# Kernel optimization log

Measured on AMD Instinct MI355X. Metric: run time of the kernel, lower is better.

Reference implementation:

```python
import jax, jax.numpy as jnp
from jax import lax

D_MODEL = 1024
BATCH = 8
SEQ = 2048
DEPTH = 2
DEC_BATCH = 128
DEC_SEQ = 1
PAST_LEN = 16384

D_POOL = D_MODEL // 2
POOL_WINDOWS = (2, 4, 8, 16)
POOL_GROUPS = len(POOL_WINDOWS)
POOL_GW = D_POOL // POOL_GROUPS
POOL_STATE = max(POOL_WINDOWS) - 1
D_RNN = D_MODEL
RNN_HEADS = 8
RNN_HD = D_RNN // RNN_HEADS
CONV_WIDTH = 4
LRU_C = 8.0
D_CHUNK = D_MODEL // 2
CHUNK = 128
CHUNK_GROUPS = 4
CHUNK_GW = D_CHUNK // CHUNK_GROUPS
N_BRANCH = 3
D_FF = 3 * D_MODEL
FFN_CONV = 3
EPS = 1e-6
IN_COLS = D_POOL + 2 * D_RNN + 2 * D_CHUNK + N_BRANCH * D_MODEL
IN_SPLITS = (D_POOL, D_POOL + D_RNN, D_POOL + 2 * D_RNN, D_POOL + 2 * D_RNN + 2 * D_CHUNK)


def rmsnorm(x, g):
    xf = x.astype(jnp.float32)
    y = xf * lax.rsqrt(jnp.mean(xf * xf, axis=-1, keepdims=True) + EPS)
    return (y * g.astype(jnp.float32)).astype(x.dtype)


def causal_dwconv(x_ext, w, b):
    c = x_ext.shape[-1]
    y = lax.conv_general_dilated(x_ext, w[:, None, :].astype(x_ext.dtype), window_strides=(1,),
                                 padding='VALID', dimension_numbers=('NWC', 'WIO', 'NWC'),
                                 feature_group_count=c)
    return y + b


def multiscale_pool(a_ext, pos, pool_w, pool_scale):
    bn, length, _ = a_ext.shape
    t = length - POOL_STATE
    af = a_ext.astype(jnp.float32)
    cs = jnp.concatenate([jnp.zeros((bn, 1, D_POOL), jnp.float32), jnp.cumsum(af, axis=1)], axis=1)
    hi = cs[:, POOL_STATE + 1:]
    lo = jnp.concatenate([cs[:, POOL_STATE + 1 - w: POOL_STATE + 1 - w + t, g * POOL_GW:(g + 1) * POOL_GW]
                          for g, w in enumerate(POOL_WINDOWS)], axis=-1)
    win = jnp.repeat(jnp.array(POOL_WINDOWS, jnp.int32), POOL_GW)
    cnt = jnp.minimum(pos[:, None] + 1, win[None, :]).astype(jnp.float32)
    d = (hi - lo) / cnt - af[:, POOL_STATE:]
    d = d.reshape(bn, t, POOL_GROUPS, POOL_GW)
    y = jnp.einsum('btgi,gij->btgj', d, pool_w.astype(jnp.float32)).reshape(bn, t, D_POOL)
    return (y * pool_scale.astype(jnp.float32)).astype(a_ext.dtype)


def block_diag(x, w, b):
    xh = x.reshape(*x.shape[:-1], RNN_HEADS, RNN_HD)
    return jnp.einsum('bthi,hij->bthj', xh, w).reshape(x.shape) + b


def _lin_combine(left, right):
    a_l, b_l = left
    a_r, b_r = right
    return a_l * a_r, a_r * b_l + b_r


def rg_lru(xc, h0, wa, ba, wx, bx, lam):
    r = jax.nn.sigmoid(block_diag(xc, wa, ba).astype(jnp.float32))
    i = jax.nn.sigmoid(block_diag(xc, wx, bx).astype(jnp.float32))
    log_a = -LRU_C * r * jax.nn.softplus(-lam.astype(jnp.float32))
    a = jnp.exp(log_a)
    b = jnp.sqrt(-jnp.expm1(2.0 * log_a)) * (i * xc.astype(jnp.float32))
    b = b.at[:, 0].add(a[:, 0] * h0.astype(jnp.float32))
    _, h = lax.associative_scan(_lin_combine, (a, b), axis=1)
    return h.astype(xc.dtype), h[:, -1].astype(xc.dtype)


def chunk_mlp(uv, vnorm_g, ws, bs):
    u, v = jnp.split(uv, 2, axis=-1)
    v = rmsnorm(v, vnorm_g)
    bn, t, _ = v.shape
    n_chunks = -(-t // CHUNK)
    tp = n_chunks * CHUNK
    vp = jnp.pad(v, ((0, 0), (0, tp - t), (0, 0))).reshape(bn, n_chunks, CHUNK, CHUNK_GROUPS, CHUNK_GW)
    mask = jnp.tril(jnp.ones((CHUNK, CHUNK), dtype=bool))
    ws_c = jnp.where(mask[None], ws, 0)
    mix = jnp.einsum('gij,bcjgd->bcigd', ws_c, vp) + jnp.swapaxes(bs, 0, 1)[:, :, None]
    mix = mix.reshape(bn, tp, D_CHUNK)[:, :t]
    return u * mix, v


def conv_ffn(xn, prefix, wg, wu, cw, cb, wd):
    g_pre = xn @ wg
    ext = jnp.concatenate([prefix.astype(g_pre.dtype), g_pre], axis=1)
    h = jax.nn.gelu(causal_dwconv(ext, cw, cb)) * (xn @ wu)
    return h @ wd, ext[:, -(FFN_CONV - 1):]


def decoder_layer(x, pos, pool_prefix, rconv_prefix, h0, ffn_prefix, lp):
    xn = rmsnorm(x, lp['norm1_g'])
    z = xn @ lp['w_in']
    a_in, b_x, b_gate, c_uv, gates = jnp.split(z, IN_SPLITS, axis=-1)
    a_ext = jnp.concatenate([pool_prefix.astype(a_in.dtype), a_in], axis=1)
    ya = multiscale_pool(a_ext, pos, lp['pool_w'], lp['pool_scale'])
    b_ext = jnp.concatenate([rconv_prefix.astype(b_x.dtype), b_x], axis=1)
    bc = causal_dwconv(b_ext, lp['rnn_conv_w'], lp['rnn_conv_b'])
    h, h_last = rg_lru(bc, h0, lp['lru_wa'], lp['lru_ba'], lp['lru_wx'], lp['lru_bx'], lp['lru_lambda'])
    yb = jax.nn.gelu(b_gate) * h
    yc, v_rows = chunk_mlp(jax.nn.gelu(c_uv), lp['chunk_vnorm_g'], lp['chunk_ws'], lp['chunk_bs'])
    ga, gb, gc = jnp.split(jax.nn.sigmoid(gates), N_BRANCH, axis=-1)
    merged = ga * (ya @ lp['w_pa']) + gb * (yb @ lp['w_pb']) + gc * (yc @ lp['w_pc'])
    x = x + merged @ lp['w_o']
    f, ffn_state = conv_ffn(rmsnorm(x, lp['norm2_g']), ffn_prefix, lp['ffn_wg'], lp['ffn_wu'],
                            lp['ffn_conv_w'], lp['ffn_conv_b'], lp['ffn_wd'])
    x = x + f
    return x, a_ext[:, -POOL_STATE:], b_ext[:, -(CONV_WIDTH - 1):], h_last, ffn_state, v_rows


def setup_inputs(seed: int = 0) -> dict:
    key = jax.random.key(seed)
    ks = jax.random.split(key, 40)
    f32 = jnp.float32

    def nrm(k, shape, scale):
        return jax.random.normal(k, shape, f32) * scale

    u = jax.random.uniform(ks[16], (DEPTH, D_RNN), f32, minval=0.9, maxval=0.999)
    s = u ** (1.0 / LRU_C)
    lam = jnp.log(s) - jnp.log1p(-s)
    return {
        'x_prompt': nrm(ks[0], (BATCH, SEQ, D_MODEL), 1.0),
        'x_sample': nrm(ks[1], (DEC_BATCH, DEC_SEQ, D_MODEL), 1.0),
        'state_pool': nrm(ks[2], (DEPTH, DEC_BATCH, POOL_STATE, D_POOL), 1.0),
        'state_rnn_conv': nrm(ks[3], (DEPTH, DEC_BATCH, CONV_WIDTH - 1, D_RNN), 1.0),
        'state_rnn_h': nrm(ks[4], (DEPTH, DEC_BATCH, D_RNN), 0.5),
        'state_ffn_conv': nrm(ks[5], (DEPTH, DEC_BATCH, FFN_CONV - 1, D_FF), 1.0),
        'norm1_g': 1.0 + nrm(ks[6], (DEPTH, D_MODEL), 0.05),
        'w_in': nrm(ks[7], (DEPTH, D_MODEL, IN_COLS), D_MODEL ** -0.5),
        'pool_w': nrm(ks[8], (DEPTH, POOL_GROUPS, POOL_GW, POOL_GW), POOL_GW ** -0.5),
        'pool_scale': 1.0 + nrm(ks[9], (DEPTH, D_POOL), 0.05),
        'rnn_conv_w': nrm(ks[10], (DEPTH, CONV_WIDTH, D_RNN), CONV_WIDTH ** -0.5),
        'rnn_conv_b': nrm(ks[11], (DEPTH, D_RNN), 0.01),
        'lru_wa': nrm(ks[12], (DEPTH, RNN_HEADS, RNN_HD, RNN_HD), RNN_HD ** -0.5),
        'lru_ba': nrm(ks[13], (DEPTH, D_RNN), 0.01),
        'lru_wx': nrm(ks[14], (DEPTH, RNN_HEADS, RNN_HD, RNN_HD), RNN_HD ** -0.5),
        'lru_bx': nrm(ks[15], (DEPTH, D_RNN), 0.01),
        'lru_lambda': lam,
        'chunk_vnorm_g': 1.0 + nrm(ks[17], (DEPTH, D_CHUNK), 0.05),
        'chunk_ws': nrm(ks[18], (DEPTH, CHUNK_GROUPS, CHUNK, CHUNK), CHUNK ** -0.5),
        'chunk_bs': 1.0 + nrm(ks[19], (DEPTH, CHUNK_GROUPS, CHUNK), 0.01),
        'w_pa': nrm(ks[20], (DEPTH, D_POOL, D_MODEL), D_POOL ** -0.5),
        'w_pb': nrm(ks[21], (DEPTH, D_RNN, D_MODEL), D_RNN ** -0.5),
        'w_pc': nrm(ks[22], (DEPTH, D_CHUNK, D_MODEL), D_CHUNK ** -0.5),
        'w_o': nrm(ks[23], (DEPTH, D_MODEL, D_MODEL), D_MODEL ** -0.5),
        'norm2_g': 1.0 + nrm(ks[24], (DEPTH, D_MODEL), 0.05),
        'ffn_wg': nrm(ks[25], (DEPTH, D_MODEL, D_FF), D_MODEL ** -0.5),
        'ffn_wu': nrm(ks[26], (DEPTH, D_MODEL, D_FF), D_MODEL ** -0.5),
        'ffn_conv_w': nrm(ks[27], (DEPTH, FFN_CONV, D_FF), FFN_CONV ** -0.5),
        'ffn_conv_b': nrm(ks[28], (DEPTH, D_FF), 0.01),
        'ffn_wd': nrm(ks[29], (DEPTH, D_FF, D_MODEL), D_FF ** -0.5),
        'final_norm_g': 1.0 + nrm(ks[30], (D_MODEL,), 0.05),
    }


def reference(x_prompt, x_sample, state_pool, state_rnn_conv, state_rnn_h, state_ffn_conv,
              norm1_g, w_in, pool_w, pool_scale, rnn_conv_w, rnn_conv_b, lru_wa, lru_ba, lru_wx, lru_bx,
              lru_lambda, chunk_vnorm_g, chunk_ws, chunk_bs, w_pa, w_pb, w_pc, w_o, norm2_g,
              ffn_wg, ffn_wu, ffn_conv_w, ffn_conv_b, ffn_wd, final_norm_g):
    bp, tp = x_prompt.shape[0], x_prompt.shape[1]
    ts = x_sample.shape[1]
    pos_p = jnp.arange(tp, dtype=jnp.int32)
    pos_s = PAST_LEN + jnp.arange(ts, dtype=jnp.int32)
    dt = x_prompt.dtype
    xp, xs = x_prompt, x_sample
    pool_p, pool_s, rc_p, rc_s, h_p, h_s, ff_p, ff_s, cv_s = [], [], [], [], [], [], [], [], []
    for l in range(DEPTH):
        lp = {'norm1_g': norm1_g[l], 'w_in': w_in[l], 'pool_w': pool_w[l], 'pool_scale': pool_scale[l],
              'rnn_conv_w': rnn_conv_w[l], 'rnn_conv_b': rnn_conv_b[l], 'lru_wa': lru_wa[l],
              'lru_ba': lru_ba[l], 'lru_wx': lru_wx[l], 'lru_bx': lru_bx[l], 'lru_lambda': lru_lambda[l],
              'chunk_vnorm_g': chunk_vnorm_g[l], 'chunk_ws': chunk_ws[l], 'chunk_bs': chunk_bs[l],
              'w_pa': w_pa[l], 'w_pb': w_pb[l], 'w_pc': w_pc[l], 'w_o': w_o[l], 'norm2_g': norm2_g[l],
              'ffn_wg': ffn_wg[l], 'ffn_wu': ffn_wu[l], 'ffn_conv_w': ffn_conv_w[l],
              'ffn_conv_b': ffn_conv_b[l], 'ffn_wd': ffn_wd[l]}
        xp, a1, b1, c1, d1, _ = decoder_layer(
            xp, pos_p, jnp.zeros((bp, POOL_STATE, D_POOL), dt), jnp.zeros((bp, CONV_WIDTH - 1, D_RNN), dt),
            jnp.zeros((bp, D_RNN), dt), jnp.zeros((bp, FFN_CONV - 1, D_FF), dt), lp)
        xs, a2, b2, c2, d2, v2 = decoder_layer(
            xs, pos_s, state_pool[l], state_rnn_conv[l], state_rnn_h[l], state_ffn_conv[l], lp)
        pool_p.append(a1); pool_s.append(a2)
        rc_p.append(b1); rc_s.append(b2)
        h_p.append(c1); h_s.append(c2)
        ff_p.append(d1); ff_s.append(d2)
        cv_s.append(v2)
    y_prompt = rmsnorm(xp, final_norm_g)
    y_sample = rmsnorm(xs, final_norm_g)
    return (y_prompt, y_sample,
            jnp.stack(pool_p), jnp.stack(pool_s),
            jnp.stack(rc_p), jnp.stack(rc_s),
            jnp.stack(h_p), jnp.stack(h_s),
            jnp.stack(ff_p), jnp.stack(ff_s),
            jnp.stack(cv_s))
```

## Files before the change

### kernel.hip

```cpp
#include <hip/hip_runtime.h>
#include <hip/hip_cooperative_groups.h>
#include <cstdio>
#include <cstdint>
namespace cg = cooperative_groups;

#define LAS __attribute__((address_space(3)))
typedef unsigned short bf16_t;
typedef short bf16x8 __attribute__((ext_vector_type(8)));
typedef float f32x4 __attribute__((ext_vector_type(4)));
typedef float f32x2 __attribute__((ext_vector_type(2)));
typedef unsigned u32x4 __attribute__((ext_vector_type(4)));
typedef unsigned u32x2 __attribute__((ext_vector_type(2)));

constexpr int DM = 1024, NB = 8, SEQ = 2048, MPR = NB * SEQ, NS = 128, MROWS = MPR + NS, MPAD = 16640, NTM = MPAD / 256;
constexpr int DPOOL = 512, DRNN = 1024, DCH = 512, DFF = 3072, INCOLS = 6656, ZC = 3584;
constexpr int NLAYER = 2, PH_PER_LAYER = 13, NPH = NLAYER * PH_PER_LAYER + 1;
constexpr size_t O_Y = 0;
constexpr size_t O_POOL_P = (size_t)MROWS * DM;
constexpr size_t O_POOL_S = O_POOL_P + (size_t)2 * NB * 15 * DPOOL;
constexpr size_t O_RC_P = O_POOL_S + (size_t)2 * NS * 15 * DPOOL;
constexpr size_t O_RC_S = O_RC_P + (size_t)2 * NB * 3 * DRNN;
constexpr size_t O_H_P = O_RC_S + (size_t)2 * NS * 3 * DRNN;
constexpr size_t O_H_S = O_H_P + (size_t)2 * NB * DRNN;
constexpr size_t O_FF_P = O_H_S + (size_t)2 * NS * DRNN;
constexpr size_t O_FF_S = O_FF_P + (size_t)2 * NB * 2 * DFF;
constexpr size_t O_CV_S = O_FF_S + (size_t)2 * NS * 2 * DFF;
constexpr size_t UE = (size_t)MPAD * 512, UB = UE * 2;
constexpr size_t WS_BAR = 16384;
constexpr size_t WS_SP = 4096;
constexpr size_t WS_XN = 1u << 20;
constexpr size_t WS_Z = WS_XN + 2 * UB;
constexpr size_t WS_Y = WS_Z + 7 * UB;
constexpr size_t WS_W = WS_Y + 4 * UB;
constexpr size_t WS_H = WS_Z + 6 * UB;
constexpr size_t W_IN = 0;
constexpr size_t W_PA = W_IN + (size_t)INCOLS * DM;
constexpr size_t W_PB = W_PA + (size_t)DM * DPOOL;
constexpr size_t W_PC = W_PB + (size_t)DM * DRNN;
constexpr size_t W_O = W_PC + (size_t)DM * DCH;
constexpr size_t W_G = W_O + (size_t)DM * DM;
constexpr size_t W_U = W_G + (size_t)DFF * DM;
constexpr size_t W_D = W_U + (size_t)DFF * DM;
constexpr size_t W_RI = W_D + (size_t)DM * DFF;
constexpr size_t W_END = W_RI + (size_t)8 * 256 * 256;
constexpr size_t WS_END = WS_W + W_END * 2;
static_assert(WS_END <= (256u << 20), "workspace");
static_assert(WS_H + 6 * UB <= WS_W + (W_G)*2, "h overlay must not reach wg/wu/wd");
constexpr int LDS_BYTES = 131072 + 2048;
#ifndef REPMASK
#define REPMASK 0u
#endif
#ifndef EXTRA_SYNCS
#define EXTRA_SYNCS 0
#endif

struct Params { const float* in[31]; float* out; unsigned char* ws; int ph_lo, ph_hi; };

__device__ __forceinline__ int tidx_of(int wvid) { unsigned z = 0u; asm volatile("" : "+v"(z));
    return wvid * 64 + (int)__builtin_amdgcn_mbcnt_hi(~0u, __builtin_amdgcn_mbcnt_lo(~0u, z)); }
#define TIDX tidx_of(wvid)
__device__ __forceinline__ float bf_lo(unsigned w) { return __builtin_bit_cast(float, w << 16); }
__device__ __forceinline__ float bf_hi(unsigned w) { return __builtin_bit_cast(float, w & 0xffff0000u); }
__device__ __forceinline__ float bf2f(bf16_t b) { return __builtin_bit_cast(float, (unsigned)b << 16); }
typedef __bf16 bf16x2_t __attribute__((ext_vector_type(2)));
__device__ __forceinline__ unsigned pk2(float lo, float hi) { f32x2 v = {lo, hi}; bf16x2_t b = __builtin_convertvector(v, bf16x2_t); return __builtin_bit_cast(unsigned, b); }
__device__ __forceinline__ bf16_t f2bf(float f) { return (bf16_t)(pk2(f, 0.f) & 0xffffu); }
struct F8 { f32x4 a, b; };
__device__ __forceinline__ F8 unpack8(u32x4 w) { F8 r; r.a[0] = bf_lo(w.x); r.a[1] = bf_hi(w.x); r.a[2] = bf_lo(w.y); r.a[3] = bf_hi(w.y); r.b[0] = bf_lo(w.z); r.b[1] = bf_hi(w.z); r.b[2] = bf_lo(w.w); r.b[3] = bf_hi(w.w); return r; }
__device__ __forceinline__ u32x4 pack8(f32x4 a, f32x4 b) { u32x4 w; w.x = pk2(a[0], a[1]); w.y = pk2(a[2], a[3]); w.z = pk2(b[0], b[1]); w.w = pk2(b[2], b[3]); return w; }
__device__ __forceinline__ float gelu_t(float x) {
    const float u = 0.7978845608f * (x + 0.044715f * x * x * x);
    const float e = __builtin_amdgcn_exp2f(-2.885390082f * u);
    return x * __builtin_amdgcn_rcpf(1.f + e);
}
__device__ __forceinline__ f32x4 gelu4(f32x4 v) { f32x4 r; r[0] = gelu_t(v[0]); r[1] = gelu_t(v[1]); r[2] = gelu_t(v[2]); r[3] = gelu_t(v[3]); return r; }
__device__ __forceinline__ float sigm(float x) { return __builtin_amdgcn_rcpf(1.f + __builtin_amdgcn_exp2f(-1.442695041f * x)); }
__device__ __forceinline__ f32x4 sigm4(f32x4 v) { f32x4 r; r[0] = sigm(v[0]); r[1] = sigm(v[1]); r[2] = sigm(v[2]); r[3] = sigm(v[3]); return r; }
__device__ __forceinline__ float wave_sum(float v) {
#pragma unroll
    for (int o = 1; o < 64; o <<= 1) v += __shfl_xor(v, o);
    return v;
// ... 232 lines not shown
    }
};
struct EpiP {
    static constexpr bool PERM = true;
    const bf16_t* G; bf16_t* M; int goff; int first;
    __device__ __forceinline__ void operator()(EPI_ARGS) const {
#pragma unroll
        for (int ai = 0; ai < 2; ++ai)
#pragma unroll
            for (int bj = 0; bj < 2; ++bj) {
                const int c = u.pn * 256 + bj * 128 + wc * 32 + 8 * fq;
                u32x4 gw[4], ow[4];
#pragma unroll
                for (int m = 0; m < 4; ++m) { const int row = u.pm * 256 + ai * 128 + wr * 64 + m * 16 + fr;
                    gw[m] = *(const u32x4*)(G + (size_t)row * 3072 + goff + c);
                    if (!first) ow[m] = *(const u32x4*)(M + (size_t)row * DM + c); }
#pragma unroll
                for (int m = 0; m < 4; ++m) { const int row = u.pm * 256 + ai * 128 + wr * 64 + m * 16 + fr;
                    const F8 gt = unpack8(gw[m]);
                    f32x4 o0 = gt.a * acc[ai][bj][m][0], o1 = gt.b * acc[ai][bj][m][1];
                    if (!first) { const F8 old = unpack8(ow[m]); o0 += old.a; o1 += old.b; }
                    *(u32x4*)(M + (size_t)row * DM + c) = pack8(o0, o1); }
                asm volatile("" ::: "memory");
            }
    }
    __device__ __forceinline__ void sample(int row, int col, f32x4 v) const {
        const u32x2 g = *(const u32x2*)(G + (size_t)row * 3072 + goff + col); u32x2* mp = (u32x2*)(M + (size_t)row * DM + col);
        f32x4 o = (f32x4){bf_lo(g.x) * v[0], bf_hi(g.x) * v[1], bf_lo(g.y) * v[2], bf_hi(g.y) * v[3]};
        if (!first) { const u32x2 old = *mp; o += (f32x4){bf_lo(old.x), bf_hi(old.x), bf_lo(old.y), bf_hi(old.y)}; }
        u32x2 w; w.x = pk2(o[0], o[1]); w.y = pk2(o[2], o[3]); *mp = w;
    }
};
struct EpiX {
    static constexpr bool PERM = false;
    const float* xin_p; const float* xin_s; float* xout;
    __device__ __forceinline__ void operator()(EPI_ARGS) const {
#pragma unroll
        for (int ai = 0; ai < 2; ++ai)
#pragma unroll
            for (int mp = 0; mp < 2; ++mp) {
                f32x4 xv[2][2][2];
#pragma unroll
                for (int mm = 0; mm < 2; ++mm) { const int row = u.pm * 256 + ai * 128 + wr * 64 + (2 * mp + mm) * 16 + fr; const float* src = xin_p + (size_t)row * DM;
#pragma unroll
                    for (int bj = 0; bj < 2; ++bj)
#pragma unroll
                        for (int n = 0; n < 2; ++n) xv[mm][bj][n] = *(const f32x4*)(src + u.pn * 256 + bj * 128 + wc * 32 + 16 * n + 4 * fq); }
#pragma unroll
                for (int mm = 0; mm < 2; ++mm) { const int row = u.pm * 256 + ai * 128 + wr * 64 + (2 * mp + mm) * 16 + fr; float* dst = xout + (size_t)row * DM;
#pragma unroll
                    for (int bj = 0; bj < 2; ++bj)
#pragma unroll
                        for (int n = 0; n < 2; ++n) *(f32x4*)(dst + u.pn * 256 + bj * 128 + wc * 32 + 16 * n + 4 * fq) = xv[mm][bj][n] + acc[ai][bj][2 * mp + mm][n]; }
                asm volatile("" ::: "memory");
            }
    }
    __device__ __forceinline__ void sample(int row, int col, f32x4 v) const {
        *(f32x4*)(xout + (size_t)row * DM + col) = *(const f32x4*)(xin_s + (size_t)(row - MPR) * DM + col) + v;
    }
};
struct EpiGpre {
    static constexpr bool PERM = true;
    bf16_t* GP; float* out; int l;
    __device__ __forceinline__ void operator()(EPI_ARGS) const {
        const bool st = ((u.pm & 7) == 7) || u.pm == 64;
#pragma unroll
        for (int ai = 0; ai < 2; ++ai)
#pragma unroll
            for (int m = 0; m < 4; ++m) {
                const int row = u.pm * 256 + ai * 128 + wr * 64 + m * 16 + fr;
#pragma unroll
                for (int bj = 0; bj < 2; ++bj) {
                    const f32x4 v0 = acc[ai][bj][m][0], v1 = acc[ai][bj][m][1];
                    const int c = u.pn * 256 + bj * 128 + wc * 32 + 8 * fq;
                    if (st) {
                        float* o = nullptr;
                        if (row < MPR) { const int t = row & 2047, b = row >> 11; if (t >= 2046) o = out + O_FF_P + ((size_t)(l * NB + b) * 2 + (t - 2046)) * DFF + c; }
                        else if (row < MROWS) { const int s = row - MPR; o = out + O_FF_S + ((size_t)(l * NS + s) * 2 + 1) * DFF + c; }
                        if (o) { *(f32x4*)o = v0; *(f32x4*)(o + 4) = v1; }
                    }
                    *(u32x4*)(GP + (size_t)row * 3072 + c) = pack8(v0, v1);
                    asm volatile("" ::: "memory");
                }
            }
    }
    __device__ __forceinline__ void sample(int row, int col, f32x4 v) const {
        *(f32x4*)(out + O_FF_S + ((size_t)(l * NS + (row - MPR)) * 2 + 1) * DFF + col) = v;
        u32x2 w; w.x = pk2(v[0], v[1]); w.y = pk2(v[2], v[3]); *(u32x2*)(GP + (size_t)row * 3072 + col) = w;
// ... 88 lines not shown
#pragma unroll
            for (int k2 = 1; k2 < 8; ++k2) v2 += part[(k2 * 8 + kw) * 64 + lane];
            E.sample2(row, h * 128 + cc + 4 * fq, v, v2);
        } else E.sample(row, n0 + 4 * fq, v);
        __syncthreads();
    }
}


__device__ __forceinline__ void transpose_item(const float* W, int K, int N, bf16_t* WT, LAS float* scr, int item, int lane) {
    const int nblk = N / 32, kb = item / nblk, nb = item % nblk, k0 = 64 * kb, n0 = 32 * nb;
    float tv[32];
#pragma unroll
    for (int i = 0; i < 32; ++i) tv[i] = W[(size_t)(k0 + 2 * i + (lane >> 5)) * N + n0 + (lane & 31)];
#pragma unroll
    for (int i = 0; i < 32; ++i) scr[(2 * i + (lane >> 5)) * 33 + (lane & 31)] = tv[i];
    asm volatile("s_waitcnt lgkmcnt(0)" ::: "memory");
    const int c = lane & 7;
#pragma unroll
    for (int j = 0; j < 4; ++j) { const int n = (lane >> 3) + 8 * j; const LAS float* s = scr + (8 * c) * 33 + n;
        u32x4 o; o.x = pk2(s[0 * 33], s[1 * 33]); o.y = pk2(s[2 * 33], s[3 * 33]); o.z = pk2(s[4 * 33], s[5 * 33]); o.w = pk2(s[6 * 33], s[7 * 33]);
        *(u32x4*)(WT + (size_t)(n0 + n) * K + k0 + 8 * c) = o; }
    asm volatile("s_waitcnt lgkmcnt(0)" ::: "memory");
}
__device__ __forceinline__ void rms_row_bf16(const float* xrow, const float* g, bf16_t* orow, int lane) {
    const f32x4* xr = (const f32x4*)xrow + lane; f32x4 v[4]; float s = 0.f;
#pragma unroll
    for (int j = 0; j < 4; ++j) { v[j] = xr[64 * j]; s += (v[j][0] * v[j][0] + v[j][1] * v[j][1]) + (v[j][2] * v[j][2] + v[j][3] * v[j][3]); }
    const float rstd = rsqrtf(wave_sum(s) * (1.f / DM) + 1e-6f);
    const f32x4* gr = (const f32x4*)g + lane; u32x2* o8 = (u32x2*)orow + lane;
#pragma unroll
    for (int j = 0; j < 4; ++j) { const f32x4 o = v[j] * rstd * gr[64 * j]; u32x2 w; w.x = pk2(o[0], o[1]); w.y = pk2(o[2], o[3]); o8[64 * j] = w; }
}
__device__ __forceinline__ void rms_rows(const float* xp, const float* xs, const float* g, bf16_t* XN, int gw, int ngw, int lane) {
    for (int row = gw; row < MPAD; row += ngw) {
        if (row < MROWS) rms_row_bf16(row < MPR ? xp + (size_t)row * DM : xs + (size_t)(row - MPR) * DM, g, XN + (size_t)row * DM, lane);
        else { u32x2* o8 = (u32x2*)(XN + (size_t)row * DM) + lane; u32x2 z; z.x = 0u; z.y = 0u;
#pragma unroll
            for (int j = 0; j < 4; ++j) o8[64 * j] = z; }
    }
}

__device__ __forceinline__ void phase_prep(const Params& p, int l, LAS unsigned char* lds, const float* xp, const float* xs, int bid, int G, const int wvid) {
    int tid = TIDX; asm volatile("" : "+v"(tid));
    const int wave = tid >> 6, lane = tid & 63;
    const int gw = bid * 8 + wave, ngw = G * 8;
    bf16_t* W = (bf16_t*)(p.ws + WS_W);
    LAS float* scr = (LAS float*)(lds + wave * 8448);
    const float* w_in = p.in[7] + (size_t)l * DM * INCOLS; const float* w_pb = p.in[21] + (size_t)l * DRNN * DM; const float* w_pc = p.in[22] + (size_t)l * DCH * DM;
    const float* w_o = p.in[23] + (size_t)l * DM * DM; const float* wg = p.in[25] + (size_t)l * DM * DFF; const float* wu = p.in[26] + (size_t)l * DM * DFF; const float* wd = p.in[29] + (size_t)l * DFF * DM;
    constexpr int I_IN = (DM / 64) * (INCOLS / 32), I_PB = (DRNN / 64) * (DM / 32), I_PC = (DCH / 64) * (DM / 32), I_O = (DM / 64) * (DM / 32), I_G = (DM / 64) * (DFF / 32), I_D = (DFF / 64) * (DM / 32);
    constexpr int NITEMS = I_IN + I_PB + I_PC + I_O + 2 * I_G + I_D;
    for (int it = gw; it < NITEMS; it += ngw) {
        int r = it;
        if (r < I_IN) { transpose_item(w_in, DM, INCOLS, W + W_IN, scr, r, lane); continue; } r -= I_IN;
        if (r < I_PB) { transpose_item(w_pb, DRNN, DM, W + W_PB, scr, r, lane); continue; } r -= I_PB;
        if (r < I_PC) { transpose_item(w_pc, DCH, DM, W + W_PC, scr, r, lane); continue; } r -= I_PC;
        if (r < I_O) { transpose_item(w_o, DM, DM, W + W_O, scr, r, lane); continue; } r -= I_O;
        if (r < I_G) { transpose_item(wg, DM, DFF, W + W_G, scr, r, lane); continue; } r -= I_G;
        if (r < I_G) { transpose_item(wu, DM, DFF, W + W_U, scr, r, lane); continue; } r -= I_G;
        transpose_item(wd, DFF, DM, W + W_D, scr, r, lane);
    }
    const int gt = bid * 512 + tid, ngt = G * 512;
    { const float* pw = p.in[8] + (size_t)l * 4 * 128 * 128; const float* ps = p.in[9] + (size_t)l * DPOOL; const float* w_pa = p.in[20] + (size_t)l * DPOOL * DM;
      for (int idx = gt; idx < DPOOL * (DM / 4); idx += ngt) { const int n = (idx & 255) * 4, kp = idx >> 8, g = kp >> 7;
          const float* pr = pw + (size_t)kp * 128; const float* sr = ps + g * 128; const float* wr_ = w_pa + (size_t)g * 128 * DM + n; f32x4 s4 = (f32x4){0.f, 0.f, 0.f, 0.f};
#pragma unroll 16
          for (int j = 0; j < 128; ++j) s4 += (pr[j] * sr[j]) * *(const f32x4*)(wr_ + (size_t)j * DM);
          W[W_PA + (size_t)n * DPOOL + kp] = f2bf(s4[0]); W[W_PA + (size_t)(n + 1) * DPOOL + kp] = f2bf(s4[1]);
          W[W_PA + (size_t)(n + 2) * DPOOL + kp] = f2bf(s4[2]); W[W_PA + (size_t)(n + 3) * DPOOL + kp] = f2bf(s4[3]); } }
    { const float* wa = p.in[12] + (size_t)l * 8 * 128 * 128; const float* wx = p.in[14] + (size_t)l * 8 * 128 * 128;
      for (int idx = gt; idx < 8 * 256 * 256; idx += ngt) { const int k = idx & 255, n = (idx >> 8) & 255, h = idx >> 16; float v = 0.f;
          if ((k >> 7) == (h & 1)) v = (n < 128 ? wa : wx)[((size_t)h * 128 + (k & 127)) * 128 + (n & 127)];
          W[W_RI + idx] = f2bf(v); } }
    if (gt < DRNN) { const float y = __expf(-p.in[16][(size_t)l * DRNN + gt]);
        const float lp = y < 0.05f ? y * (1.f - y * (0.5f - y * (0.33333334f - y * (0.25f - y * 0.2f)))) : __logf(1.f + y);
        ((float*)(p.ws + WS_SP))[gt] = -8.f * lp; }
    rms_rows(xp, xs, p.in[6] + (size_t)l * DM, (bf16_t*)(p.ws + WS_XN), gw, ngw, lane);
}

__device__ __forceinline__ void phase_mix(const Params& p, int l, LAS unsigned char* lds, int bid, int G, const int wvid) {
    int tid = TIDX; asm volatile("" : "+v"(tid));
    const int wave = tid >> 6, lane = tid & 63;
    const bf16_t* Za = (const bf16_t*)(p.ws + WS_Z); const bf16_t* Zbx = Za + UE; const bf16_t* Zgu = Za + 5 * UE; const bf16_t* Zgv = Za + 6 * UE;
    bf16_t* Y0 = (bf16_t*)(p.ws + WS_Y); bf16_t* Yd = Y0 + 2 * UE; bf16_t* Yc = Y0 + 3 * UE;
    const float* vg = p.in[17] + (size_t)l * DCH; const float* cws = p.in[18] + (size_t)l * 4 * 128 * 128; const float* cbs = p.in[19] + (size_t)l * 4 * 128;
    if (bid < 128) {
        const int r0 = bid * 128;
        LAS float* rstd = (LAS float*)lds; LAS bf16_t* VT = (LAS bf16_t*)(lds + 1024);
        { const int j = tid >> 2, q = tid & 3; const u32x4* src = (const u32x4*)(Zgv + (size_t)(r0 + j) * DCH + q * 128); float s = 0.f;
#pragma unroll
          for (int i = 0; i < 16; ++i) { const F8 v = unpack8(src[i]); s += (v.a[0] * v.a[0] + v.a[1] * v.a[1]) + (v.a[2] * v.a[2] + v.a[3] * v.a[3]) + (v.b[0] * v.b[0] + v.b[1] * v.b[1]) + (v.b[2] * v.b[2] + v.b[3] * v.b[3]); }
          s += __shfl_xor(s, 1); s += __shfl_xor(s, 2);
          if (q == 0) rstd[j] = rsqrtf(s * (1.f / DCH) + 1e-6f); }
        __syncthreads();
        const int fr = lane & 15, fq = lane >> 4;
        for (int g = 0; g < 4; ++g) {
            { const int j = tid >> 2, q = tid & 3; const float rs = rstd[j];
              const u32x4* src = (const u32x4*)(Zgv + (size_t)(r0 + j) * DCH + g * 128 + q * 32); const float* gg = vg + g * 128 + q * 32;
#pragma unroll
              for (int i = 0; i < 4; ++i) { const F8 v = unpack8(src[i]); const f32x4 g0 = *(const f32x4*)(gg + 8 * i), g1 = *(const f32x4*)(gg + 8 * i + 4);
                  const int d = q * 32 + 8 * i;
#pragma unroll
                  for (int e = 0; e < 4; ++e) { VT[(d + e) * 136 + j] = f2bf(v.a[e] * rs * g0[e]); VT[(d + 4 + e) * 136 + j] = f2bf(v.b[e] * rs * g1[e]); } } }
            __syncthreads();
            const int i = 16 * wave + fr; bf16x8 af[4];
#pragma unroll
            for (int ks = 0; ks < 4; ++ks) { const int k0 = 32 * ks + 8 * fq; const float* wrow = cws + ((size_t)g * 128 + i) * 128 + k0;
                const f32x4 a0 = *(const f32x4*)wrow, a1 = *(const f32x4*)(wrow + 4); u32x4 w;
                w.x = pk2(k0 + 0 <= i ? a0[0] : 0.f, k0 + 1 <= i ? a0[1] : 0.f); w.y = pk2(k0 + 2 <= i ? a0[2] : 0.f, k0 + 3 <= i ? a0[3] : 0.f);
                w.z = pk2(k0 + 4 <= i ? a1[0] : 0.f, k0 + 5 <= i ? a1[1] : 0.f); w.w = pk2(k0 + 6 <= i ? a1[2] : 0.f, k0 + 7 <= i ? a1[3] : 0.f);
// ... 97 lines not shown
        __syncthreads();
        { float carry = 0.f;
          for (int k = 0; k < sg; ++k) carry = sPg[k * 32 + ch] * carry + sHg[k * 32 + ch];
#pragma unroll
          for (int k = 0; k < 8; ++k) { const int o = (sg * 8 + k) * 32 + ch; sC[o] = carry; carry = sP[o] * carry + sH[o]; }
          if (sg == 15) p.out[O_H_P + ((size_t)l * NB + b) * DRNN + c0 + ch] = carry; }
        __syncthreads();
        { const int o = seg * 32 + lg * 8; h0 = *(LAS f32x4*)(sC + o); h1 = *(LAS f32x4*)(sC + o + 4); }
#pragma unroll
        for (int t = 0; t < 16; ++t) { const F8 la = unpack8(*(const u32x4*)(LA + base + (size_t)t * DRNN)), bv = unpack8(*(const u32x4*)(BV + base + (size_t)t * DRNN)), gt = unpack8(*(const u32x4*)(GB + base + (size_t)t * DRNN));
            f32x4 a0, a1;
#pragma unroll
            for (int e = 0; e < 4; ++e) { a0[e] = __builtin_amdgcn_exp2f(1.442695041f * la.a[e]); a1[e] = __builtin_amdgcn_exp2f(1.442695041f * la.b[e]); }
            h0 = a0 * h0 + bv.a; h1 = a1 * h1 + bv.b;
            *(u32x4*)(Y0 + base + (size_t)t * DRNN) = pack8(gt.a * h0, gt.b * h1); }
        __syncthreads();
    }
    { const float* hin = p.in[4] + (size_t)l * NS * DRNN; float* oh = p.out + O_H_S + (size_t)l * NS * DRNN;
      for (int idx = bid * 512 + tid; idx < NS * DRNN; idx += G * 512) { const size_t off = (size_t)MPR * DRNN + idx;
          const float a = __expf(bf2f(LA[off])), h = a * hin[idx] + bf2f(BV[off]); oh[idx] = h; Y0[off] = f2bf(bf2f(GB[off]) * h); } }
}

__device__ __forceinline__ void phase_merge(const Params& p, int bid, int NG, const int wvid) {
    const bf16_t* G = (const bf16_t*)(p.ws + WS_Z); bf16_t* XN = (bf16_t*)(p.ws + WS_XN);
    int tid = TIDX; asm volatile("" : "+v"(tid));
    for (int idx = bid * 512 + tid; idx < MPAD * 128; idx += NG * 512) { const int row = idx >> 7, c = (idx & 127) * 8;
        const bf16_t* gr = G + (size_t)row * 3072 + c; const F8 a = unpack8(*(const u32x4*)gr), b = unpack8(*(const u32x4*)(gr + 1024)), d = unpack8(*(const u32x4*)(gr + 2048));
        *(u32x4*)(XN + (size_t)row * DM + c) = pack8(a.a + b.a + d.a, a.b + b.b + d.b); }
}

__device__ __forceinline__ void phase_final(const Params& p, int bid, int G, const int wvid) {
    int tid = TIDX; asm volatile("" : "+v"(tid));
    const int wave = tid >> 6, lane = tid & 63; const float* g = p.in[30];
    for (int row = bid * 8 + wave; row < MROWS; row += G * 8) {
        f32x4* xr = (f32x4*)(p.out + (size_t)row * DM) + lane; f32x4 v[4]; float s = 0.f;
#pragma unroll
        for (int j = 0; j < 4; ++j) { v[j] = xr[64 * j]; s += (v[j][0] * v[j][0] + v[j][1] * v[j][1]) + (v[j][2] * v[j][2] + v[j][3] * v[j][3]); }
        const float rstd = rsqrtf(wave_sum(s) * (1.f / DM) + 1e-6f); const f32x4* gr = (const f32x4*)g + lane;
#pragma unroll
        for (int j = 0; j < 4; ++j) xr[64 * j] = v[j] * rstd * gr[64 * j];
    }
}


#define XB_TMO      128
#define XB_XCNT(j)  (256  + 64 * (j))
#define XB_XSUB(j)  (1280 + 64 * (j))
#define XB_XGEN(j)  (2304 + 64 * (j))
#define XB_TOP      3328
#define XB_TOPGEN   3392
#define XCD_BAR_WORDS 3456
#define XB_SPIN_CAP (1u << 18)
__device__ __forceinline__ unsigned xb_ld(unsigned* p)              { return __hip_atomic_load(p, __ATOMIC_RELAXED, __HIP_MEMORY_SCOPE_AGENT); }
__device__ __forceinline__ unsigned xb_add(unsigned* p, unsigned v) { return __hip_atomic_fetch_add(p, v, __ATOMIC_RELAXED, __HIP_MEMORY_SCOPE_AGENT); }
__device__ __forceinline__ unsigned xb_xcc_id() { return (unsigned)__builtin_amdgcn_s_getreg((3 << 11) | 20) & 0xFu; }
#define XB_SPIN(cond, bar) do { unsigned _sp = 0; while (cond) { __builtin_amdgcn_s_sleep(1); \
    if ((++_sp & 255u) == 0u) { if (xb_ld(&(bar)[XB_TMO])) break; if (_sp > XB_SPIN_CAP) { atomicAdd(&(bar)[XB_TMO], 1u); break; } } } } while (0)
__device__ __forceinline__ void xcd_barrier_complete(unsigned* bar, unsigned x, unsigned G, unsigned& nloc, unsigned& nx) {
    unsigned sum, cnt, mine, sp = 0u;
    for (;;) {
        sum = 0u; cnt = 0u; mine = 0u;
#pragma unroll
        for (unsigned j = 0; j < 16; ++j) { const unsigned c = xb_ld(&bar[XB_XCNT(j)]); sum += c; cnt += (c > 0u) ? 1u : 0u; mine = (j == x) ? c : mine; }
        if (sum == G) break;
        __builtin_amdgcn_s_sleep(1);
        if ((++sp & 255u) == 0u) { if (xb_ld(&bar[XB_TMO])) break; if (sp > XB_SPIN_CAP) { atomicAdd(&bar[XB_TMO], 1u); break; } }
    }
// ... 5 lines not shown
    if (TIDX == 0) {
        const unsigned x = xb_xcc_id();
        __builtin_amdgcn_s_waitcnt(0);
        unsigned nloc = st[0], nx = st[1];
        if (nloc == 0u) { xcd_barrier_complete(bar, x, G, nloc, nx); st[0] = nloc; st[1] = nx; }
        const unsigned old = xb_add(&bar[XB_XSUB(x)], 1u);
        const unsigned gen = old / nloc;
        if (old + 1u == (gen + 1u) * nloc) {
            __builtin_amdgcn_fence(__ATOMIC_RELEASE, "agent");
            asm volatile("s_waitcnt vmcnt(0)" ::: "memory");
            const unsigned og = xb_add(&bar[XB_TOP], 1u);
            const unsigned tg = og / nx;
            if (og + 1u == (tg + 1u) * nx) xb_add(&bar[XB_TOPGEN], 1u);
            else XB_SPIN(xb_ld(&bar[XB_TOPGEN]) == tg, bar);
            __builtin_amdgcn_fence(__ATOMIC_ACQUIRE, "agent");
            xb_add(&bar[XB_XGEN(x)], 1u);
            asm volatile("s_waitcnt vmcnt(0)" ::: "memory");
        } else {
            XB_SPIN(xb_ld(&bar[XB_XGEN(x)]) == gen, bar);
            __builtin_amdgcn_fence(__ATOMIC_ACQUIRE, "agent");
            asm volatile("s_waitcnt vmcnt(0)" ::: "memory");
        }
    }
    __syncthreads();
}

__global__ void __launch_bounds__(512, 2) mega(Params pk) {
    extern __shared__ __attribute__((aligned(16))) unsigned char shm[];
    LAS unsigned char* lds = (LAS unsigned char*)shm;
    cg::grid_group grid = cg::this_grid();
    const int wvid = __builtin_amdgcn_readfirstlane((int)threadIdx.x >> 6);
    volatile LAS unsigned* bst = (volatile LAS unsigned*)(lds + 131072 + 1024);
    if (TIDX < 2) bst[TIDX] = 0u;
    if (blockIdx.x == 0) for (int i = TIDX; i < XCD_BAR_WORDS; i += 512) ((unsigned*)(pk.ws + WS_BAR))[i] = 0u;
    __syncthreads();
    bool posted = false;
    for (int ph = pk.ph_lo; ph < pk.ph_hi; ++ph) {
        Params p = pk; int G = gridDim.x, bid = blockIdx.x;
        asm volatile("" : "+s"(p.ws), "+s"(p.out), "+s"(G), "+s"(bid));
        bf16_t* XN = (bf16_t*)(p.ws + WS_XN); bf16_t* Z = (bf16_t*)(p.ws + WS_Z); bf16_t* Y0 = (bf16_t*)(p.ws + WS_Y); bf16_t* W = (bf16_t*)(p.ws + WS_W); bf16_t* H = (bf16_t*)(p.ws + WS_H);
        if (ph == NPH - 1) { phase_final(p, bid, G, wvid); }
        else {
            const int l = ph / PH_PER_LAYER, k = ph % PH_PER_LAYER;
            const float* xp = l == 0 ? p.in[0] : p.out; const float* xs = l == 0 ? p.in[1] : p.out + (size_t)MPR * DM;
            pg8::Order S; pg8::Gemm g;
            for (int rep = ((REPMASK >> k) & 1u) ? 2 : 1; rep > 0; --rep)
            switch (k) {
            case 0: phase_prep(p, l, lds, xp, xs, bid, G, wvid); break;
            case 1: { S.init(NTM, ZC / 256, G, bid, 0); g = {XN, W + W_IN, DM, DM, DM}; EpiZ E{Z, p.out, l}; pg8::gemm_phase(lds, g, S, E, wvid); } break;
            case 2: phase_mix(p, l, lds, bid, G, wvid); break;
            case 3: { S.init(64, 8, G, bid, 1); g = {Y0, W + W_RI, DRNN, 256, 256};
                      EpiRI E{Y0, Z + UE, Z + 5 * UE, p.in[13] + (size_t)l * DRNN, p.in[15] + (size_t)l * DRNN, (const float*)(p.ws + WS_SP)}; pg8::gemm_phase(lds, g, S, E, wvid);
                      sample_gemm<true>(lds, Y0 + (size_t)MPR * DRNN, DRNN, W + W_RI, 256, 256, 64, bid, G, E, wvid); } break;
            case 4: phase_scan(p, l, lds, bid, G, wvid); break;
            case 5: { S.init(64, 12, G, bid, 0); g = {XN, W + W_IN + (size_t)ZC * DM, DM, DM, DM}; EpiG E{Z}; pg8::gemm_phase(lds, g, S, E, wvid);
                      sample_gemm<false>(lds, XN + (size_t)MPR * DM, DM, W + W_IN + (size_t)ZC * DM, DM, DM, 3072 / 16, bid, G, E, wvid); } break;
            case 6: { { S.init(64, 4, G, bid, 0); g = {Y0 + 2 * UE, W + W_PA, DPOOL, DPOOL, DPOOL}; EpiP E{Z, XN, 0, 1}; pg8::gemm_phase(lds, g, S, E, wvid);
                        sample_gemm<false>(lds, Y0 + 2 * UE + (size_t)MPR * DPOOL, DPOOL, W + W_PA, DPOOL, DPOOL, 64, bid, G, E, wvid); }
                      { S.init(64, 4, G, bid, 0); g = {Y0, W + W_PB, DRNN, DRNN, DRNN}; EpiP E{Z, XN, 1024, 0}; pg8::gemm_phase(lds, g, S, E, wvid);
                        sample_gemm<false>(lds, Y0 + (size_t)MPR * DRNN, DRNN, W + W_PB, DRNN, DRNN, 64, bid, G, E, wvid); }
                      { S.init(64, 4, G, bid, 0); g = {Y0 + 3 * UE, W + W_PC, DCH, DCH, DCH}; EpiP E{Z, XN, 2048, 0}; pg8::gemm_phase(lds, g, S, E, wvid);
                        sample_gemm<false>(lds, Y0 + 3 * UE + (size_t)MPR * DCH, DCH, W + W_PC, DCH, DCH, 64, bid, G, E, wvid); } } break;
            case 7: break;
            case 8: { S.init(64, 4, G, bid, 0); g = {XN, W + W_O, DM, DM, DM}; EpiX E{xp, xs, p.out}; pg8::gemm_phase(lds, g, S, E, wvid);
                      sample_gemm<false>(lds, XN + (size_t)MPR * DM, DM, W + W_O, DM, DM, 64, bid, G, E, wvid); } break;
            case 9: { int tid = TIDX; asm volatile("" : "+v"(tid)); const int wave = tid >> 6, lane = tid & 63; rms_rows(p.out, p.out + (size_t)MPR * DM, p.in[24] + (size_t)l * DM, XN, bid * 8 + wave, G * 8, lane); } break;
            case 10: { S.init(64, 12, G, bid, 0); g = {XN, W + W_G, DM, DM, DM}; EpiGpre E{Z, p.out, l}; pg8::gemm_phase(lds, g, S, E, wvid);
                       sample_gemm<false>(lds, XN + (size_t)MPR * DM, DM, W + W_G, DM, DM, 192, bid, G, E, wvid); } break;
            case 11: { S.init(64, 12, G, bid, 0); g = {XN, W + W_U, DM, DM, DM};
                       EpiH E{Z, H, p.in[27] + (size_t)l * 3 * DFF, p.in[28] + (size_t)l * DFF, p.in[5] + (size_t)l * NS * 2 * DFF}; pg8::gemm_phase(lds, g, S, E, wvid);
                       sample_gemm<false>(lds, XN + (size_t)MPR * DM, DM, W + W_U, DM, DM, 192, bid, G, E, wvid); } break;
            default: { S.init(64, 4, G, bid, 0); g = {H, W + W_D, DFF, DFF, DFF}; EpiX E{p.out, p.out + (size_t)MPR * DM, p.out}; pg8::gemm_phase(lds, g, S, E, wvid);
                       sample_gemm<false>(lds, H + (size_t)MPR * DFF, DFF, W + W_D, DFF, DFF, 64, bid, G, E, wvid); } break;
            }
        }
        if (ph + 1 < pk.ph_hi && (ph % PH_PER_LAYER) != 7) {
            if (!posted) {
                grid.sync(); posted = true;
                if (TIDX == 0) (void)xb_add(&((unsigned*)(pk.ws + WS_BAR))[XB_XCNT(xb_xcc_id())], 1u);
            } else xcd_barrier((unsigned*)(pk.ws + WS_BAR), bst, (unsigned)gridDim.x, wvid);
            for (int e = 0; e < EXTRA_SYNCS; ++e) xcd_barrier((unsigned*)(pk.ws + WS_BAR), bst, (unsigned)gridDim.x, wvid);
        }
    }
}

extern "C" void kernel_launch(void* const* d_in, const int* in_sizes, int n_in, void* d_out, int out_size, void* d_ws, size_t ws_size, hipStream_t stream) {
    static int grid = 0;
    if (grid == 0) {
        int dev = 0, cus = 0, per_cu = 0;
        hipGetDevice(&dev);
        hipDeviceGetAttribute(&cus, hipDeviceAttributeMultiprocessorCount, dev);
        if (hipFuncSetAttribute((const void*)mega, hipFuncAttributeMaxDynamicSharedMemorySize, LDS_BYTES) != hipSuccess) fprintf(stderr, "kernel_launch: hipFuncSetAttribute failed\n");
        if (hipOccupancyMaxActiveBlocksPerMultiprocessor(&per_cu, (const void*)mega, 512, LDS_BYTES) != hipSuccess || per_cu < 1) { fprintf(stderr, "kernel_launch: occupancy query says %d blocks per CU\n", per_cu); per_cu = 1; }
        (void)hipGetLastError();
        grid = cus;
        if (n_in != 31 || ws_size < WS_END) fprintf(stderr, "kernel_launch: unexpected n_in %d / ws_size %zu (need %zu)\n", n_in, ws_size, (size_t)WS_END);
    }
    Params p{};
    for (int i = 0; i < 31; ++i) p.in[i] = (const float*)d_in[i];
    p.out = (float*)d_out; p.ws = (unsigned char*)d_ws; p.ph_lo = 0; p.ph_hi = NPH;
    void* args[] = {&p};
    hipError_t e = hipLaunchCooperativeKernel((const void*)mega, dim3(grid), dim3(512), args, LDS_BYTES, stream);
    if (e != hipSuccess) fprintf(stderr, "cooperative launch failed: %s (grid %d)\n", hipGetErrorString(e), grid);
}
```

Before: 2.154 ms.

## Fuse RMSNorm into residual GEMM epilogues via cross-tile row sum-of-squares exchange

```diff
diff --git a/kernel.hip b/kernel.hip
--- a/kernel.hip
+++ b/kernel.hip
@@ -27,6 +27,9 @@
 constexpr size_t O_CV_S = O_FF_S + (size_t)2 * NS * 2 * DFF;
 constexpr size_t UE = (size_t)MPAD * 512, UB = UE * 2;
 constexpr size_t WS_BAR = 16384;
+constexpr size_t WS_SSP = 65536;
+constexpr size_t WS_CNT = 524288;
+constexpr int CNT_WORDS = 4 * 64 * 16;
 constexpr size_t WS_SP = 4096;
 constexpr size_t WS_XN = 1u << 20;
 constexpr size_t WS_Z = WS_XN + 2 * UB;
@@ -46,7 +49,8 @@
 constexpr size_t WS_END = WS_W + W_END * 2;
 static_assert(WS_END <= (256u << 20), "workspace");
 static_assert(WS_H + 6 * UB <= WS_W + (W_G)*2, "h overlay must not reach wg/wu/wd");
-constexpr int LDS_BYTES = 131072 + 2048;
+constexpr int LDS_BYTES = 131072 + 2048 + 4096;
+constexpr int LDS_PART = 131072 + 2048;
 #ifndef REPMASK
 #define REPMASK 0u
 #endif
@@ -345,9 +349,10 @@
     }
 };
 struct EpiX {
-    static constexpr bool PERM = false;
+    static constexpr bool PERM = true;
     const float* xin_p; const float* xin_s; float* xout;
-    __device__ __forceinline__ void operator()(EPI_ARGS) const {
+    int mode; float* SSP; unsigned* cnt; const float* gn; bf16_t* XNo; LAS unsigned char* lds;
+    __device__ __forceinline__ void operator()(f32x4 (&acc)[2][2][4][2], const Unit& u, int wr, int wc, int fr, int fq) const {
 #pragma unroll
         for (int ai = 0; ai < 2; ++ai)
 #pragma unroll
@@ -358,15 +363,63 @@
 #pragma unroll
                     for (int bj = 0; bj < 2; ++bj)
 #pragma unroll
-                        for (int n = 0; n < 2; ++n) xv[mm][bj][n] = *(const f32x4*)(src + u.pn * 256 + bj * 128 + wc * 32 + 16 * n + 4 * fq); }
+                        for (int n = 0; n < 2; ++n) xv[mm][bj][n] = *(const f32x4*)(src + u.pn * 256 + bj * 128 + wc * 32 + 8 * fq + 4 * n); }
 #pragma unroll
                 for (int mm = 0; mm < 2; ++mm) { const int row = u.pm * 256 + ai * 128 + wr * 64 + (2 * mp + mm) * 16 + fr; float* dst = xout + (size_t)row * DM;
 #pragma unroll
                     for (int bj = 0; bj < 2; ++bj)
 #pragma unroll
-                        for (int n = 0; n < 2; ++n) *(f32x4*)(dst + u.pn * 256 + bj * 128 + wc * 32 + 16 * n + 4 * fq) = xv[mm][bj][n] + acc[ai][bj][2 * mp + mm][n]; }
+                        for (int n = 0; n < 2; ++n) { acc[ai][bj][2 * mp + mm][n] += xv[mm][bj][n];
+                            if (mode != 2) *(f32x4*)(dst + u.pn * 256 + bj * 128 + wc * 32 + 8 * fq + 4 * n) = acc[ai][bj][2 * mp + mm][n]; } }
                 asm volatile("" ::: "memory");
             }
+        if (mode == 0) return;
+        LAS float* part = (LAS float*)(lds + LDS_PART);
+#pragma unroll
+        for (int ai = 0; ai < 2; ++ai)
+#pragma unroll
+            for (int m = 0; m < 4; ++m) { float ss = 0.f;
+#pragma unroll
+                for (int bj = 0; bj < 2; ++bj)
+#pragma unroll
+                    for (int n = 0; n < 2; ++n) { const f32x4 v = acc[ai][bj][m][n]; ss += (v[0] * v[0] + v[1] * v[1]) + (v[2] * v[2] + v[3] * v[3]); }
+                ss += __shfl_xor(ss, 16); ss += __shfl_xor(ss, 32);
+                if (fq == 0) part[wc * 256 + ai * 128 + wr * 64 + m * 16 + fr] = ss; }
+        asm volatile("s_waitcnt vmcnt(0) lgkmcnt(0)" ::: "memory"); __builtin_amdgcn_s_barrier(); asm volatile("" ::: "memory");
+        const int tl = (wr * 4 + wc) * 64 + fq * 16 + fr;
+        if (tl < 256) __hip_atomic_store(SSP + (size_t)(u.pm * 256 + tl) * 4 + u.pn, (part[tl] + part[256 + tl]) + (part[512 + tl] + part[768 + tl]), __ATOMIC_RELAXED, __HIP_MEMORY_SCOPE_AGENT);
+        asm volatile("s_waitcnt vmcnt(0) lgkmcnt(0)" ::: "memory"); __builtin_amdgcn_s_barrier(); asm volatile("" ::: "memory");
+        if (tl == 0) {
+            unsigned* c = cnt + u.pm * 16;
+            (void)__hip_atomic_fetch_add(c, 1u, __ATOMIC_RELAXED, __HIP_MEMORY_SCOPE_AGENT);
+            unsigned sp = 0u;
+            while (__hip_atomic_load(c, __ATOMIC_RELAXED, __HIP_MEMORY_SCOPE_AGENT) < 4u) { __builtin_amdgcn_s_sleep(1); if (++sp > (1u << 20)) break; }
+        }
+        asm volatile("" ::: "memory"); __builtin_amdgcn_s_barrier(); asm volatile("" ::: "memory");
+        if (tl < 256) { float* q = SSP + (size_t)(u.pm * 256 + tl) * 4;
+            const float t = (__hip_atomic_load(q, __ATOMIC_RELAXED, __HIP_MEMORY_SCOPE_AGENT) + __hip_atomic_load(q + 1, __ATOMIC_RELAXED, __HIP_MEMORY_SCOPE_AGENT))
+                          + (__hip_atomic_load(q + 2, __ATOMIC_RELAXED, __HIP_MEMORY_SCOPE_AGENT) + __hip_atomic_load(q + 3, __ATOMIC_RELAXED, __HIP_MEMORY_SCOPE_AGENT));
+            part[tl] = rsqrtf(t * (1.f / DM) + 1e-6f); }
+        asm volatile("s_waitcnt vmcnt(0) lgkmcnt(0)" ::: "memory"); __builtin_amdgcn_s_barrier(); asm volatile("" ::: "memory");
+        f32x4 g4[2][2];
+#pragma unroll
+        for (int bj = 0; bj < 2; ++bj)
+#pragma unroll
+            for (int n = 0; n < 2; ++n) g4[bj][n] = *(const f32x4*)(gn + u.pn * 256 + bj * 128 + wc * 32 + 8 * fq + 4 * n);
+#pragma unroll
+        for (int ai = 0; ai < 2; ++ai) {
+            float rs[4];
+#pragma unroll
+            for (int m = 0; m < 4; ++m) rs[m] = part[ai * 128 + wr * 64 + m * 16 + fr];
+#pragma unroll
+            for (int m = 0; m < 4; ++m) { const int row = u.pm * 256 + ai * 128 + wr * 64 + m * 16 + fr;
+#pragma unroll
+                for (int bj = 0; bj < 2; ++bj) { const int c = u.pn * 256 + bj * 128 + wc * 32 + 8 * fq;
+                    const f32x4 o0 = acc[ai][bj][m][0] * rs[m] * g4[bj][0], o1 = acc[ai][bj][m][1] * rs[m] * g4[bj][1];
+                    if (mode == 2) { *(f32x4*)(xout + (size_t)row * DM + c) = o0; *(f32x4*)(xout + (size_t)row * DM + c + 4) = o1; }
+                    else *(u32x4*)(XNo + (size_t)row * DM + c) = pack8(o0, o1); } }
+            asm volatile("" ::: "memory");
+        }
     }
     __device__ __forceinline__ void sample(int row, int col, f32x4 v) const {
         *(f32x4*)(xout + (size_t)row * DM + col) = *(const f32x4*)(xin_s + (size_t)(row - MPR) * DM + col) + v;
@@ -521,8 +574,8 @@
 #pragma unroll
     for (int j = 0; j < 4; ++j) { const f32x4 o = v[j] * rstd * gr[64 * j]; u32x2 w; w.x = pk2(o[0], o[1]); w.y = pk2(o[2], o[3]); o8[64 * j] = w; }
 }
-__device__ __forceinline__ void rms_rows(const float* xp, const float* xs, const float* g, bf16_t* XN, int gw, int ngw, int lane) {
-    for (int row = gw; row < MPAD; row += ngw) {
+__device__ __forceinline__ void rms_rows(const float* xp, const float* xs, const float* g, bf16_t* XN, int gw, int ngw, int lane, int row0) {
+    for (int row = row0 + gw; row < MPAD; row += ngw) {
         if (row < MROWS) rms_row_bf16(row < MPR ? xp + (size_t)row * DM : xs + (size_t)(row - MPR) * DM, g, XN + (size_t)row * DM, lane);
         else { u32x2* o8 = (u32x2*)(XN + (size_t)row * DM) + lane; u32x2 z; z.x = 0u; z.y = 0u;
 #pragma unroll
@@ -565,7 +618,7 @@
     if (gt < DRNN) { const float y = __expf(-p.in[16][(size_t)l * DRNN + gt]);
         const float lp = y < 0.05f ? y * (1.f - y * (0.5f - y * (0.33333334f - y * (0.25f - y * 0.2f)))) : __logf(1.f + y);
         ((float*)(p.ws + WS_SP))[gt] = -8.f * lp; }
-    rms_rows(xp, xs, p.in[6] + (size_t)l * DM, (bf16_t*)(p.ws + WS_XN), gw, ngw, lane);
+    rms_rows(xp, xs, p.in[6] + (size_t)l * DM, (bf16_t*)(p.ws + WS_XN), gw, ngw, lane, l == 0 ? 0 : MPR);
 }
 
 __device__ __forceinline__ void phase_mix(const Params& p, int l, LAS unsigned char* lds, int bid, int G, const int wvid) {
@@ -729,7 +782,7 @@
 __device__ __forceinline__ void phase_final(const Params& p, int bid, int G, const int wvid) {
     int tid = TIDX; asm volatile("" : "+v"(tid));
     const int wave = tid >> 6, lane = tid & 63; const float* g = p.in[30];
-    for (int row = bid * 8 + wave; row < MROWS; row += G * 8) {
+    for (int row = MPR + bid * 8 + wave; row < MROWS; row += G * 8) {
         f32x4* xr = (f32x4*)(p.out + (size_t)row * DM) + lane; f32x4 v[4]; float s = 0.f;
 #pragma unroll
         for (int j = 0; j < 4; ++j) { v[j] = xr[64 * j]; s += (v[j][0] * v[j][0] + v[j][1] * v[j][1]) + (v[j][2] * v[j][2] + v[j][3] * v[j][3]); }
@@ -801,7 +854,8 @@
     const int wvid = __builtin_amdgcn_readfirstlane((int)threadIdx.x >> 6);
     volatile LAS unsigned* bst = (volatile LAS unsigned*)(lds + 131072 + 1024);
     if (TIDX < 2) bst[TIDX] = 0u;
-    if (blockIdx.x == 0) for (int i = TIDX; i < XCD_BAR_WORDS; i += 512) ((unsigned*)(pk.ws + WS_BAR))[i] = 0u;
+    if (blockIdx.x == 0) { for (int i = TIDX; i < XCD_BAR_WORDS; i += 512) ((unsigned*)(pk.ws + WS_BAR))[i] = 0u;
+                           for (int i = TIDX; i < CNT_WORDS; i += 512) ((unsigned*)(pk.ws + WS_CNT))[i] = 0u; }
     __syncthreads();
     bool posted = false;
     for (int ph = pk.ph_lo; ph < pk.ph_hi; ++ph) {
@@ -831,15 +885,15 @@
                       { S.init(64, 4, G, bid, 0); g = {Y0 + 3 * UE, W + W_PC, DCH, DCH, DCH}; EpiP E{Z, XN, 2048, 0}; pg8::gemm_phase(lds, g, S, E, wvid);
                         sample_gemm<false>(lds, Y0 + 3 * UE + (size_t)MPR * DCH, DCH, W + W_PC, DCH, DCH, 64, bid, G, E, wvid); } } break;
             case 7: break;
-            case 8: { S.init(64, 4, G, bid, 0); g = {XN, W + W_O, DM, DM, DM}; EpiX E{xp, xs, p.out}; pg8::gemm_phase(lds, g, S, E, wvid);
+            case 8: { S.init(64, 4, G, bid, 0); g = {XN, W + W_O, DM, DM, DM}; EpiX E{xp, xs, p.out, 1, (float*)(p.ws + WS_SSP), (unsigned*)(p.ws + WS_CNT) + (l * 2) * 64 * 16, p.in[24] + (size_t)l * DM, XN, lds}; pg8::gemm_phase(lds, g, S, E, wvid);
                       sample_gemm<false>(lds, XN + (size_t)MPR * DM, DM, W + W_O, DM, DM, 64, bid, G, E, wvid); } break;
-            case 9: { int tid = TIDX; asm volatile("" : "+v"(tid)); const int wave = tid >> 6, lane = tid & 63; rms_rows(p.out, p.out + (size_t)MPR * DM, p.in[24] + (size_t)l * DM, XN, bid * 8 + wave, G * 8, lane); } break;
+            case 9: { int tid = TIDX; asm volatile("" : "+v"(tid)); const int wave = tid >> 6, lane = tid & 63; rms_rows(p.out, p.out + (size_t)MPR * DM, p.in[24] + (size_t)l * DM, XN, bid * 8 + wave, G * 8, lane, MPR); } break;
             case 10: { S.init(64, 12, G, bid, 0); g = {XN, W + W_G, DM, DM, DM}; EpiGpre E{Z, p.out, l}; pg8::gemm_phase(lds, g, S, E, wvid);
                        sample_gemm<false>(lds, XN + (size_t)MPR * DM, DM, W + W_G, DM, DM, 192, bid, G, E, wvid); } break;
             case 11: { S.init(64, 12, G, bid, 0); g = {XN, W + W_U, DM, DM, DM};
                        EpiH E{Z, H, p.in[27] + (size_t)l * 3 * DFF, p.in[28] + (size_t)l * DFF, p.in[5] + (size_t)l * NS * 2 * DFF}; pg8::gemm_phase(lds, g, S, E, wvid);
                        sample_gemm<false>(lds, XN + (size_t)MPR * DM, DM, W + W_U, DM, DM, 192, bid, G, E, wvid); } break;
-            default: { S.init(64, 4, G, bid, 0); g = {H, W + W_D, DFF, DFF, DFF}; EpiX E{p.out, p.out + (size_t)MPR * DM, p.out}; pg8::gemm_phase(lds, g, S, E, wvid);
+            default: { S.init(64, 4, G, bid, 0); g = {H, W + W_D, DFF, DFF, DFF}; EpiX E{p.out, p.out + (size_t)MPR * DM, p.out, l + 1 < NLAYER ? 1 : 2, (float*)(p.ws + WS_SSP), (unsigned*)(p.ws + WS_CNT) + (l * 2 + 1) * 64 * 16, l + 1 < NLAYER ? p.in[6] + (size_t)(l + 1) * DM : p.in[30], XN, lds}; pg8::gemm_phase(lds, g, S, E, wvid);
                        sample_gemm<false>(lds, H + (size_t)MPR * DFF, DFF, W + W_D, DFF, DFF, 64, bid, G, E, wvid); } break;
             }
         }
```

Result: faster. 2.090 ms (-3.0%).
